# Kernel optimization log

Measured on AMD Instinct MI355X. Metric: run time of the kernel, lower is better.

The kernel has to match this reference:

```python
"""Hybrid bidirectional encoder block (DEPTH layers, post-norm DeepNorm trunk).

Each layer runs one mixer sub-layer on the residual stream h (BATCH, SEQ, D_MODEL).
A single combined input projection feeds two parallel branches:
  A: short gated convolution y = B * conv3(C * u), widened by a SiLU gate path.
  B: differential attention (two softmax maps per head, difference weighted by a
     learned lambda) with a symmetric ALiBi penalty -m_h*|t-s|, per-head RMSNorm,
     widened by a SiLU gate path.
Each branch is projected to D_MODEL, merged by per-channel sigmoid gates computed
from the input, and passed through one output projection. Residual update:
  r = alpha*h + mixer(h);  r = r + sigmoid(r W_g) * (p[i] W_p);  h = LayerNorm(r).
Inputs: x (BATCH, SEQ, D_MODEL), p (DEPTH, BATCH, SEQ, PLE_DIM) + parameters.
Output: (BATCH, SEQ, D_MODEL).
"""
import math
import jax, jax.numpy as jnp
from jax import lax
import numpy as np

D_MODEL = 1024
BATCH = 32
SEQ = 2048
DEPTH = 1

PLE_DIM = 256
CONV_WIDTH = 1024
CONV_K = 3
N_HEADS = 8
HEAD_DIM = 64
V_DIM = 2 * HEAD_DIM
ATTN_WIDTH = N_HEADS * V_DIM
QK_WIDTH = N_HEADS * 2 * HEAD_DIM
Q_BLOCK = 128
LN_EPS = 1e-5
RMS_EPS = 1e-5

BRANCH_COLS = (CONV_WIDTH, CONV_WIDTH, CONV_WIDTH, CONV_WIDTH,
               QK_WIDTH, QK_WIDTH, ATTN_WIDTH, ATTN_WIDTH,
               D_MODEL, D_MODEL)
TOTAL_COLS = sum(BRANCH_COLS)
SPLIT_POINTS = tuple(int(s) for s in np.cumsum(BRANCH_COLS)[:-1])


def alibi_slopes():
    return jnp.asarray(np.float32(2.0) ** (-8.0 * np.arange(1, N_HEADS + 1, dtype=np.float32) / N_HEADS))


def layer_norm(x, g, b):
    xf = x.astype(jnp.float32)
    mu = jnp.mean(xf, axis=-1, keepdims=True)
    xc = xf - mu
    var = jnp.mean(xc * xc, axis=-1, keepdims=True)
    y = xc * lax.rsqrt(var + LN_EPS) * g.astype(jnp.float32) + b.astype(jnp.float32)
    return y.astype(x.dtype)


def rms_norm(x, g):
    xf = x.astype(jnp.float32)
    y = xf * lax.rsqrt(jnp.mean(xf * xf, axis=-1, keepdims=True) + RMS_EPS) * g.astype(jnp.float32)
    return y.astype(x.dtype)


def short_conv_branch(u, c, bgate, z, conv_w, conv_b, w_proj):
    h = c * u
    h = lax.conv_general_dilated(
        h, conv_w[:, None, :], window_strides=(1,),
        padding=[(CONV_K // 2, CONV_K // 2)],
        dimension_numbers=("NWC", "WIO", "NWC"),
        feature_group_count=CONV_WIDTH) + conv_b
    y = bgate * h * jax.nn.silu(z)
    return y @ w_proj


def diff_attention_branch(q, k, v, z, lq1, lk1, lq2, lk2, subln_g, w_proj, slopes, lambda_init):
    bsz, seq, _ = q.shape
    q = q.reshape(bsz, seq, N_HEADS, 2, HEAD_DIM) * (HEAD_DIM ** -0.5)
    k = k.reshape(bsz, seq, N_HEADS, 2, HEAD_DIM)
    v = v.reshape(bsz, seq, N_HEADS, V_DIM)
    lam = (jnp.exp(jnp.sum(lq1.astype(jnp.float32) * lk1.astype(jnp.float32)))
           - jnp.exp(jnp.sum(lq2.astype(jnp.float32) * lk2.astype(jnp.float32)))
           + lambda_init)
    n_blocks = seq // Q_BLOCK
    q_blocks = q.reshape(bsz, n_blocks, Q_BLOCK, N_HEADS, 2, HEAD_DIM).transpose(1, 0, 2, 3, 4, 5)
    q_pos = jnp.arange(seq, dtype=jnp.int32).reshape(n_blocks, Q_BLOCK)
    k_pos = jnp.arange(seq, dtype=jnp.int32)

    def attend(args):
        qb, qp = args
        logits = jnp.einsum("bqhmd,bkhmd->bhmqk", qb, k).astype(jnp.float32)
        dist = jnp.abs(qp[:, None] - k_pos[None, :]).astype(jnp.float32)
        logits = logits - slopes[:, None, None, None] * dist
        probs = jax.nn.softmax(logits, axis=-1)
        weights = probs[:, :, 0] - lam * probs[:, :, 1]
        return jnp.einsum("bhqk,bkhe->bqhe", weights.astype(v.dtype), v)

    o = lax.map(attend, (q_blocks, q_pos))
    o = o.transpose(1, 0, 2, 3, 4).reshape(bsz, seq, N_HEADS, V_DIM)
    o = rms_norm(o, subln_g) * (1.0 - lambda_init)
    o = o.reshape(bsz, seq, ATTN_WIDTH) * jax.nn.silu(z)
    return o @ w_proj


def setup_inputs(seed: int = 0) -> dict:
    key = jax.random.key(seed)
    ks = jax.random.split(key, 17)
    beta = (8.0 * DEPTH) ** -0.25
    f32 = jnp.float32
    col_scale = jnp.concatenate([
        jnp.full((n,), s, dtype=f32) for n, s in zip(
            BRANCH_COLS, (beta, 1.0, 1.0, 1.0, 1.0, 1.0, beta, 1.0, 1.0, 1.0))])
    x = jax.random.normal(ks[0], (BATCH, SEQ, D_MODEL), f32)
    p = jax.random.normal(ks[1], (DEPTH, BATCH, SEQ, PLE_DIM), f32)
    w_in = jax.random.normal(ks[2], (DEPTH, D_MODEL, TOTAL_COLS), f32) * (D_MODEL ** -0.5) * col_scale
    conv_w = jax.random.normal(ks[3], (DEPTH, CONV_K, CONV_WIDTH), f32) * (CONV_K ** -0.5)
    conv_b = 0.01 * jax.random.normal(ks[4], (DEPTH, CONV_WIDTH), f32)
    w_proj_a = jax.random.normal(ks[5], (DEPTH, CONV_WIDTH, D_MODEL), f32) * (CONV_WIDTH ** -0.5) * beta
    lambda_q1 = 0.1 * jax.random.normal(ks[6], (DEPTH, HEAD_DIM), f32)
    lambda_k1 = 0.1 * jax.random.normal(ks[7], (DEPTH, HEAD_DIM), f32)
    lambda_q2 = 0.1 * jax.random.normal(ks[8], (DEPTH, HEAD_DIM), f32)
    lambda_k2 = 0.1 * jax.random.normal(ks[9], (DEPTH, HEAD_DIM), f32)
    subln_g = 1.0 + 0.01 * jax.random.normal(ks[10], (DEPTH, V_DIM), f32)
    w_proj_b = jax.random.normal(ks[11], (DEPTH, ATTN_WIDTH, D_MODEL), f32) * (ATTN_WIDTH ** -0.5) * beta
    w_out = jax.random.normal(ks[12], (DEPTH, D_MODEL, D_MODEL), f32) * (D_MODEL ** -0.5) * beta
    w_ple = jax.random.normal(ks[13], (DEPTH, PLE_DIM, D_MODEL), f32) * (PLE_DIM ** -0.5)
    w_ple_gate = jax.random.normal(ks[14], (DEPTH, D_MODEL, D_MODEL), f32) * (D_MODEL ** -0.5)
    ln_g = 1.0 + 0.01 * jax.random.normal(ks[15], (DEPTH, D_MODEL), f32)
    ln_b = 0.01 * jax.random.normal(ks[16], (DEPTH, D_MODEL), f32)
    return {"x": x, "p": p, "w_in": w_in, "conv_w": conv_w, "conv_b": conv_b,
            "w_proj_a": w_proj_a, "lambda_q1": lambda_q1, "lambda_k1": lambda_k1,
            "lambda_q2": lambda_q2, "lambda_k2": lambda_k2, "subln_g": subln_g,
            "w_proj_b": w_proj_b, "w_out": w_out, "w_ple": w_ple,
            "w_ple_gate": w_ple_gate, "ln_g": ln_g, "ln_b": ln_b}


def reference(x, p, w_in, conv_w, conv_b, w_proj_a, lambda_q1, lambda_k1, lambda_q2,
              lambda_k2, subln_g, w_proj_b, w_out, w_ple, w_ple_gate, ln_g, ln_b):
    alpha = (2.0 * DEPTH) ** 0.25
    slopes = alibi_slopes()
    h = x
    for i in range(DEPTH):
        lambda_init = 0.8 - 0.6 * math.exp(-0.3 * i)
        proj = h @ w_in[i]
        u, c, bg, za, q, k, v, zb, ga, gb = jnp.split(proj, SPLIT_POINTS, axis=-1)
        y_a = short_conv_branch(u, c, bg, za, conv_w[i], conv_b[i], w_proj_a[i])
        y_b = diff_attention_branch(q, k, v, zb, lambda_q1[i], lambda_k1[i], lambda_q2[i],
                                    lambda_k2[i], subln_g[i], w_proj_b[i], slopes, lambda_init)
        merged = jax.nn.sigmoid(ga) * y_a + jax.nn.sigmoid(gb) * y_b
        r = alpha * h + merged @ w_out[i]
        r = r + jax.nn.sigmoid(r @ w_ple_gate[i]) * (p[i] @ w_ple[i])
        h = layer_norm(r, ln_g[i], ln_b[i])
    return h
```

## Files before the change

### kernel.hip

```cpp
#include <hip/hip_runtime.h>
#include <cstdio>
#include <cstdint>
__device__ __forceinline__ int fresh_tid(int wave_s) { int l; asm volatile("v_mbcnt_lo_u32_b32 %0, -1, 0\n\tv_mbcnt_hi_u32_b32 %0, -1, %0" : "=v"(l)); return wave_s * 64 + l; }
namespace pg8 {
#define PG8_LAS __attribute__((address_space(3)))
typedef unsigned short bf16_t;
typedef short bf16x8 __attribute__((ext_vector_type(8)));
typedef float f32x4 __attribute__((ext_vector_type(4)));
typedef unsigned u32x4 __attribute__((ext_vector_type(4)));
constexpr int BM = 256, BK = 64, HALF = 128, HTB = HALF * BK * 2  , STAGE_BYTES = 8 * HTB, NXCD = 8, WGM = 8;

__host__ __device__ __forceinline__ int lds_byte(int r, int c) { const int st = (r >> 4) * 2 + (c >> 5), rr = r & 15, cc = c & 31, ob = rr * 64 + cc * 2; return st * 1024 + (ob ^ (((ob >> 9) & 1) << 5)); }
__host__ __device__ __forceinline__ void stage_rc(int b, int& R, int& C) { const int st = b / 1024, sb = b % 1024, swz = sb ^ (((sb >> 9) & 1) << 5); R = (st >> 1) * 16 + swz / 64; C = (st & 1) * 32 + (swz % 64) / 2; }
__host__ __device__ __forceinline__ int perm32(int rho) { const int n = rho >> 4, i = rho & 15; return 8 * (i >> 2) + 4 * n + (i & 3); }

struct Unit { int pm, pn, sel; };
struct Gemm { const bf16_t* A; const bf16_t* Bt; int M, N, K; const bf16_t* A2; const bf16_t* Bt2; };

struct StaticOrder {
    int nM, nN, nwg, G, c;
    __host__ __device__ void init(int M, int N, int G_, int c_) { nM = M / BM; nN = N / BM; nwg = nM * nN; G = G_; c = c_; }
    __host__ __device__ bool next(int i, Unit& u) const {
        const long L = (long)i * G + c; if (L >= nwg) return false;
        int wgid = (int)L; { const int q = nwg / NXCD, r = nwg % NXCD, xcd = wgid % NXCD, off = wgid / NXCD; wgid = (xcd < r ? xcd * (q + 1) : r * (q + 1) + (xcd - r) * q) + off; }
// ... 158 lines not shown
constexpr size_t WS_K = 5 * SLOT;
constexpr size_t WS_VT = 6 * SLOT;
constexpr size_t WS_SZB = 7 * SLOT;
constexpr size_t WS_END = 8 * SLOT;

constexpr int LDS_BYTES = 147456;

struct Args {
    const float* x; const float* p; const float* w_in; const float* conv_w; const float* conv_b; const float* w_proj_a;
    const float* lq1; const float* lk1; const float* lq2; const float* lk2; const float* subln_g; const float* w_proj_b;
    const float* w_out; const float* w_ple; const float* w_ple_gate; const float* ln_g; const float* ln_b;
    float* out; unsigned char* ws;
};

__device__ __forceinline__ unsigned f2bf(float f) { unsigned u = __builtin_bit_cast(unsigned, f); return (u + 0x7fffu + ((u >> 16) & 1u)) >> 16; }
__device__ __forceinline__ unsigned pk2(float lo, float hi) { return cvt_pk_bf16(lo, hi); }
__device__ __forceinline__ float bf_lo(unsigned u) { return __builtin_bit_cast(float, u << 16); }
__device__ __forceinline__ float bf_hi(unsigned u) { return __builtin_bit_cast(float, u & 0xffff0000u); }
__device__ __forceinline__ float sigmoidf_(float v) { return __builtin_amdgcn_rcpf(1.0f + __builtin_amdgcn_exp2f(-v * LOG2E)); }
__device__ __forceinline__ f32x4 sig4(f32x4 v) { return (f32x4){sigmoidf_(v[0]), sigmoidf_(v[1]), sigmoidf_(v[2]), sigmoidf_(v[3])}; }
__device__ __forceinline__ u32x4 pack8(f32x4 a, f32x4 b) { u32x4 w; w.x = pk2(a[0], a[1]); w.y = pk2(a[2], a[3]); w.z = pk2(b[0], b[1]); w.w = pk2(b[2], b[3]); return w; }
__device__ __forceinline__ void unpack8(u32x4 w, f32x4& a, f32x4& b) { a = (f32x4){bf_lo(w.x), bf_hi(w.x), bf_lo(w.y), bf_hi(w.y)}; b = (f32x4){bf_lo(w.z), bf_hi(w.z), bf_lo(w.w), bf_hi(w.w)}; }

struct PanelOrder {
    int panel, nN;
    __host__ __device__ bool next(int i, Unit& u) const { if (i >= nN) return false; u.pm = panel; u.pn = i; u.sel = 0; return true; }
    __device__ __forceinline__ void a_ready(const Unit&) const {}
    __device__ __forceinline__ void done(const Unit&) const {}
};
struct EpiProj {
    static constexpr bool PERM = true, AFTER_DRAIN = false, FUSED2 = false;
    bf16_t *hcu, *gap, *q, *k, *szb, *sga, *sgb;
    __device__ __forceinline__ void operator()(const f32x4 (&acc)[2][2][4][2], const Unit& u, int wr, int wc, int fr, int fq) const {
        const int row0 = u.pm * BM + wr * 64 + fr;
        if (u.pn < 16) {
            bf16_t* base = (wc < 2) ? hcu : gap;
            const int col = u.pn * 64 + (wc & 1) * 32 + 8 * fq;
#pragma unroll
            for (int ai = 0; ai < 2; ++ai)
#pragma unroll
                for (int m = 0; m < 4; ++m) {
                    f32x4 a0 = acc[ai][0][m][0], a1 = acc[ai][0][m][1], b0 = acc[ai][1][m][0], b1 = acc[ai][1][m][1];
                    if (wc >= 2) { b0 = b0 * sig4(b0); b1 = b1 * sig4(b1); }
                    *(u32x4*)(base + (size_t)(row0 + ai * HALF + m * 16) * DM + col) = pack8(a0 * b0, a1 * b1);
                }
        } else {
            const int t = (u.pn - 16) >> 2;
            bf16_t* base = sga;
            if (t < 3) base = q + (size_t)(t == 2 ? 3 : t) * (SLOT / 2);
            const int col = ((u.pn - 16) & 3) * 256 + wc * 32 + 8 * fq;
#pragma unroll
            for (int ai = 0; ai < 2; ++ai)
#pragma unroll
                for (int m = 0; m < 4; ++m)
#pragma unroll
                    for (int bj = 0; bj < 2; ++bj) {
                        f32x4 v0 = acc[ai][bj][m][0], v1 = acc[ai][bj][m][1];
                        if (t == 0) { v0 = v0 * QSCALE; v1 = v1 * QSCALE; }
                        else if (t == 2) { v0 = v0 * sig4(v0); v1 = v1 * sig4(v1); }
                        else if (t >= 3) { v0 = sig4(v0); v1 = sig4(v1); }
                        const unsigned row = (unsigned)(row0 + ai * HALF + m * 16), cc = (unsigned)(col + bj * HALF);
                        unsigned off = row * DM + cc;
                        if (t >= 3) off = (row >> 8) * 524288u + (unsigned)(t - 3) * 262144u + (row & 255u) * DM + cc;
                        if (t == 1) off = (((((row >> 11) * 8u + (cc >> 7)) * 2u + ((cc >> 6) & 1u)) * 32u + ((row & 2047u) >> 6)) * 64u + (row & 63u)) * 64u + (cc & 63u);
                        *(u32x4*)(base + off) = pack8(v0, v1);
                    }
        }
    }
};
struct EpiVT {
    static constexpr bool PERM = true, AFTER_DRAIN = false, FUSED2 = false;
    bf16_t* vT;
    __device__ __forceinline__ void operator()(const f32x4 (&acc)[2][2][4][2], const Unit& u, int wr, int wc, int fr, int fq) const {
        const int row0 = u.pm * BM + wr * 64 + fr;
        const int col0 = u.pn * BM + wc * 32 + 8 * fq;
        const int b = col0 >> 11;
#pragma unroll
        for (int ai = 0; ai < 2; ++ai)
#pragma unroll
            for (int m = 0; m < 4; ++m)
#pragma unroll
                for (int bj = 0; bj < 2; ++bj) {
                    const int row = row0 + ai * HALF + m * 16, s = (col0 & 2047) + bj * HALF;
                    *(u32x4*)(vT + ((size_t)(((b * 8 + (row >> 7)) * 32 + (s >> 6)) * 128 + (row & 127))) * 64 + (s & 63)) = pack8(acc[ai][bj][m][0], acc[ai][bj][m][1]);
                }
    }
};
struct EpiStore {
    static constexpr bool PERM = true, AFTER_DRAIN = false, FUSED2 = false;
    bf16_t* O; static constexpr int ldc = DM;
    __device__ __forceinline__ void operator()(const f32x4 (&acc)[2][2][4][2], const Unit& u, int wr, int wc, int fr, int fq) const {
        const int row0 = u.pm * BM + wr * 64 + fr, col0 = u.pn * BM + wc * 32 + 8 * fq;
#pragma unroll
        for (int ai = 0; ai < 2; ++ai)
#pragma unroll
            for (int m = 0; m < 4; ++m)
#pragma unroll
                for (int bj = 0; bj < 2; ++bj)
                    *(u32x4*)(O + (size_t)(row0 + ai * HALF + m * 16) * ldc + col0 + bj * HALF) = pack8(acc[ai][bj][m][0], acc[ai][bj][m][1]);
    }
};
template <int MODE> struct EpiGate {
    static constexpr bool PERM = true, AFTER_DRAIN = false, FUSED2 = false;
    const bf16_t* gate; bf16_t* O;
    __device__ __forceinline__ void operator()(const f32x4 (&acc)[2][2][4][2], const Unit& u, int wr, int wc, int fr, int fq) const {
        const int row0 = u.pm * BM + wr * 64 + fr, col0 = u.pn * BM + wc * 32 + 8 * fq;
        const unsigned gbase = (unsigned)u.pm * 524288u + (unsigned)MODE * 262144u + (unsigned)(wr * 64 + fr) * DM + (unsigned)col0;
        const unsigned obase = (unsigned)row0 * DM + (unsigned)col0;
        u32x4 gv[2][2][2], tv[2][2][2];
#define EG_LOAD(q) do { _Pragma("unroll") for (int ml = 0; ml < 2; ++ml) _Pragma("unroll") for (int bj = 0; bj < 2; ++bj) { const int ai = (q) >> 1, m = 2 * ((q) & 1) + ml; \
            gv[(q) & 1][ml][bj] = *(const u32x4*)(gate + gbase + (unsigned)(ai * HALF + m * 16) * DM + bj * HALF); \
            if (MODE == 1) tv[(q) & 1][ml][bj] = *(const u32x4*)(O + (obase + (unsigned)((ai * HALF + m * 16) * DM + bj * HALF))); } } while (0)
#define EG_PROC(q) do { _Pragma("unroll") for (int ml = 0; ml < 2; ++ml) _Pragma("unroll") for (int bj = 0; bj < 2; ++bj) { const int ai = (q) >> 1, m = 2 * ((q) & 1) + ml; \
            f32x4 g0, g1; unpack8(gv[(q) & 1][ml][bj], g0, g1); \
            f32x4 v0 = g0 * acc[ai][bj][m][0], v1 = g1 * acc[ai][bj][m][1]; \
            if (MODE == 1) { f32x4 t0, t1; unpack8(tv[(q) & 1][ml][bj], t0, t1); v0 = v0 + t0; v1 = v1 + t1; } \
            *(u32x4*)(O + (obase + (unsigned)((ai * HALF + m * 16) * DM + bj * HALF))) = pack8(v0, v1); } } while (0)
        EG_LOAD(0); EG_LOAD(1); EG_PROC(0); EG_LOAD(2); EG_PROC(1); EG_LOAD(3); EG_PROC(2); EG_PROC(3);
#undef EG_LOAD
#undef EG_PROC
    }
};
struct EpiMerge {
    static constexpr bool PERM = true, AFTER_DRAIN = false, FUSED2 = true;
    const bf16_t* gate; bf16_t* O;
    __device__ __forceinline__ void operator()(f32x4 (&acc)[2][2][4][2], const Unit& u, int wr, int wc, int fr, int fq) const {
        const int row0 = u.pm * BM + wr * 64 + fr, col0 = u.pn * BM + wc * 32 + 8 * fq;
        const unsigned gbase = (unsigned)u.pm * 524288u + (unsigned)(wr * 64 + fr) * DM + (unsigned)col0;
        const unsigned obase = (unsigned)row0 * DM + (unsigned)col0;
        u32x4 ga_[2][2][2], gb_[2][2][2];
#define EM_LOAD(q) do { _Pragma("unroll") for (int ml = 0; ml < 2; ++ml) _Pragma("unroll") for (int bj = 0; bj < 2; ++bj) { const int ai = (q) >> 1, m = 2 * ((q) & 1) + ml; \
            const unsigned go_ = gbase + (unsigned)((ai * HALF + m * 16) * DM + bj * HALF); \
            gb_[(q) & 1][ml][bj] = *(const u32x4*)(gate + go_ + 262144u); if (!u.sel) ga_[(q) & 1][ml][bj] = *(const u32x4*)(gate + go_); } } while (0)
#define EM_PROC(q) do { _Pragma("unroll") for (int ml = 0; ml < 2; ++ml) _Pragma("unroll") for (int bj = 0; bj < 2; ++bj) { const int ai = (q) >> 1, m = 2 * ((q) & 1) + ml; \
            f32x4 b0, b1; unpack8(gb_[(q) & 1][ml][bj], b0, b1); \
            if (!u.sel) { f32x4 a0, a1; unpack8(ga_[(q) & 1][ml][bj], a0, a1); \
                _Pragma("unroll") for (int i = 0; i < 4; ++i) { acc[ai][bj][m][0][i] *= a0[i] * __builtin_amdgcn_rcpf(__builtin_fmaxf(b0[i], 1e-30f)); acc[ai][bj][m][1][i] *= a1[i] * __builtin_amdgcn_rcpf(__builtin_fmaxf(b1[i], 1e-30f)); } } \
            else { *(u32x4*)(O + (obase + (unsigned)((ai * HALF + m * 16) * DM + bj * HALF))) = pack8(acc[ai][bj][m][0] * b0, acc[ai][bj][m][1] * b1); } } } while (0)
        EM_LOAD(0); EM_LOAD(1); EM_PROC(0); EM_LOAD(2); EM_PROC(1); EM_LOAD(3); EM_PROC(2); EM_PROC(3);
#undef EM_LOAD
#undef EM_PROC
    }
};
struct PanelOrder2 {
    int panel, nN;
    __host__ __device__ bool next(int i, Unit& u) const { if (i >= 2 * nN) return false; u.pm = panel; u.pn = i >> 1; u.sel = i & 1; return true; }
    __device__ __forceinline__ void a_ready(const Unit&) const {}
    __device__ __forceinline__ void done(const Unit&) const {}
};
struct EpiRes {
    static constexpr bool PERM = true, AFTER_DRAIN = false, FUSED2 = false;
    const float* x; float* r; bf16_t* rb;
    __device__ __forceinline__ void operator()(const f32x4 (&acc)[2][2][4][2], const Unit& u, int wr, int wc, int fr, int fq) const {
        const int row0 = u.pm * BM + wr * 64 + fr, col0 = u.pn * BM + wc * 32 + 8 * fq;
        const unsigned obase = (unsigned)row0 * DM + (unsigned)col0;
        f32x4 xs[2][2][2][2];
#define ER_LOAD(q) do { _Pragma("unroll") for (int ml = 0; ml < 2; ++ml) _Pragma("unroll") for (int bj = 0; bj < 2; ++bj) { const int ai = (q) >> 1, m = 2 * ((q) & 1) + ml; \
            const unsigned off = obase + (unsigned)((ai * HALF + m * 16) * DM + bj * HALF); \
            xs[(q) & 1][ml][bj][0] = *(const f32x4*)(x + off); xs[(q) & 1][ml][bj][1] = *(const f32x4*)(x + off + 4); } } while (0)
#define ER_PROC(q) do { _Pragma("unroll") for (int ml = 0; ml < 2; ++ml) _Pragma("unroll") for (int bj = 0; bj < 2; ++bj) { const int ai = (q) >> 1, m = 2 * ((q) & 1) + ml; \
            const unsigned off = obase + (unsigned)((ai * HALF + m * 16) * DM + bj * HALF); \
            const f32x4 v0 = xs[(q) & 1][ml][bj][0] * ALPHA + acc[ai][bj][m][0], v1 = xs[(q) & 1][ml][bj][1] * ALPHA + acc[ai][bj][m][1]; \
            *(u32x4*)(rb + off) = pack8(v0, v1); } } while (0)
        ER_LOAD(0); ER_LOAD(1); ER_PROC(0); ER_LOAD(2); ER_PROC(1); ER_LOAD(3); ER_PROC(2); ER_PROC(3);
#undef ER_LOAD
#undef ER_PROC
    }
};
struct EpiPle {
    static constexpr bool PERM = true, AFTER_DRAIN = false, FUSED2 = false;
    bf16_t* ple;
    __device__ __forceinline__ void operator()(const f32x4 (&acc)[2][2][4][2], const Unit& u, int wr, int wc, int fr, int fq) const {
        const int row0 = u.pm * BM + wr * 64 + fr, col0 = u.pn * BM + wc * 32 + 8 * fq;
        const unsigned obase = (unsigned)row0 * DM + (unsigned)col0;
        u32x4 ev[2][2][2];
#define EP_LOAD(q) do { _Pragma("unroll") for (int ml = 0; ml < 2; ++ml) _Pragma("unroll") for (int bj = 0; bj < 2; ++bj) { const int ai = (q) >> 1, m = 2 * ((q) & 1) + ml; \
            ev[(q) & 1][ml][bj] = *(const u32x4*)(ple + (obase + (unsigned)((ai * HALF + m * 16) * DM + bj * HALF))); } } while (0)
#define EP_PROC(q) do { _Pragma("unroll") for (int ml = 0; ml < 2; ++ml) _Pragma("unroll") for (int bj = 0; bj < 2; ++bj) { const int ai = (q) >> 1, m = 2 * ((q) & 1) + ml; \
            f32x4 e0, e1; unpack8(ev[(q) & 1][ml][bj], e0, e1); \
            *(u32x4*)(ple + (obase + (unsigned)((ai * HALF + m * 16) * DM + bj * HALF))) = pack8(sig4(acc[ai][bj][m][0]) * e0, sig4(acc[ai][bj][m][1]) * e1); } } while (0)
        EP_LOAD(0); EP_LOAD(1); EP_PROC(0); EP_LOAD(2); EP_PROC(1); EP_LOAD(3); EP_PROC(2); EP_PROC(3);
#undef EP_LOAD
#undef EP_PROC
    }
};

template <int CTRL> __device__ __forceinline__ float dppf(float v) { return __builtin_bit_cast(float, __builtin_amdgcn_update_dpp(0, __builtin_bit_cast(int, v), CTRL, 0xf, 0xf, true)); }
__device__ __forceinline__ float row16_sum(float v) { v += dppf<0xB1>(v); v += dppf<0x4E>(v); v += dppf<0x141>(v); v += dppf<0x140>(v); return v; }
__device__ __forceinline__ void swap16(float v, float& a, float& b) { a = v; b = v; asm volatile("s_nop 1\n\tv_permlane16_swap_b32 %0, %1\n\ts_nop 1" : "+v"(a), "+v"(b)); }
__device__ __forceinline__ void swap32(float v, float& a, float& b) { a = v; b = v; asm volatile("s_nop 1\n\tv_permlane32_swap_b32 %0, %1\n\ts_nop 1" : "+v"(a), "+v"(b)); }
__device__ __forceinline__ float xor16_sum(float v) { float a, b; swap16(v, a, b); return a + b; }
__device__ __forceinline__ float xor32_sum(float v) { float a, b; swap32(v, a, b); return a + b; }
__device__ __forceinline__ float xor32_max(float v) { float a, b; swap32(v, a, b); return __builtin_fmaxf(a, b); }
__device__ __forceinline__ float wave_sum(float v) { return xor32_sum(xor16_sum(row16_sum(v))); }
__device__ __forceinline__ void transpose_item(const float* W, int K, int N, bf16_t* WT, int k0, int n_src, int n_dst, LAS float* scr, int lane) {
#pragma unroll 8
    for (int i = 0; i < 32; ++i) { const int kk = 2 * i + (lane >> 5); scr[kk * 33 + (lane & 31)] = W[(size_t)(k0 + kk) * N + n_src + (lane & 31)]; }
    asm volatile("s_waitcnt lgkmcnt(0)" ::: "memory");
    const int c = lane & 7;
#pragma unroll
    for (int j = 0; j < 4; ++j) { const int n = (lane >> 3) + 8 * j; const LAS float* s = scr + (8 * c) * 33 + n;
        u32x4 o; o.x = pk2(s[0 * 33], s[1 * 33]); o.y = pk2(s[2 * 33], s[3 * 33]); o.z = pk2(s[4 * 33], s[5 * 33]); o.w = pk2(s[6 * 33], s[7 * 33]);
        *(u32x4*)(WT + (size_t)(n_dst + n) * K + k0 + 8 * c) = o; }
    asm volatile("s_waitcnt lgkmcnt(0)" ::: "memory");
}
__device__ __forceinline__ int win_colmap(int np) {
    if (np < 4096) { const int tile = np >> 8, half = (np >> 7) & 1, c = np & 127, which = c >> 6, ch = 64 * tile + (c & 63);
        const int base = half == 0 ? (which == 0 ? 0 : 2048) : (which == 0 ? 1024 : 3072); return base + ch; }
    if (np < 6144) return np;
    if (np < NMAIN) return np + 1024;
    return 6144 + (np - NMAIN);
}
__device__ __forceinline__ void cvt_rows(const float* src, bf16_t* dst, size_t n8, int gtid, int gthreads) {
    for (size_t i = gtid; i < n8; i += gthreads) {
        const f32x4 a = *(const f32x4*)(src + i * 8), b = *(const f32x4*)(src + i * 8 + 4);
        *(u32x4*)(dst + i * 8) = pack8(a, b);
    }
}

__device__ __forceinline__ int crow(int r, int hi) { return (r & 3) + 8 * (r >> 2) + 4 * hi; }
__device__ __forceinline__ float max3f(float a, float b, float c) { float r; asm("v_max3_f32 %0, %1, %2, %3" : "=v"(r) : "v"(a), "v"(b), "v"(c)); return r; }
constexpr int KSLOT = 16384, VSLOT = 16384, ATT_K = 0, ATT_V = 3 * KSLOT, ATT_X = 0, ATT_WS = 131072;
__device__ __forceinline__ void glds16(const void* g, LAS unsigned char* l) { __builtin_amdgcn_global_load_lds((const unsigned*)g, (LAS unsigned*)l, 16, 0, 0); }

__device__ __forceinline__ void attn_unit(LAS unsigned char* lds, const bf16_t* __restrict__ q, const bf16_t* __restrict__ k, const bf16_t* __restrict__ vT,
                                          const bf16_t* __restrict__ szb, bf16_t* __restrict__ o_out, const float* __restrict__ subln_g, float lam, int b, int h, int qb, int wave_s) {
    int tid_ = fresh_tid(wave_s);
    const int tid = tid_, lane = tid & 63, r32 = lane & 31, hi = lane >> 5; const int wid = __builtin_amdgcn_readfirstlane(tid >> 6);
    const int mp = wid >> 2, wq = wid & 3;
    const float m2 = __builtin_amdgcn_exp2f(-(float)(h + 1)) * LOG2E;
    LAS float* wsf = (LAS float*)(lds + ATT_WS) + wid * 64;
    const int T0 = qb * 128 + wq * 32, tpos = T0 + r32;
    const int krow = (r32 & 0x13) | ((r32 & 4) << 1) | ((r32 & 8) >> 1);
    const int kr = 8 * wid + (lane >> 3);
    const unsigned kgo = (unsigned)((b * 8 + h) * 2 * 32 * 4096 + kr * 64 + (((lane & 7) ^ ((kr >> 1) & 7)) * 8));
    const unsigned vgo = (unsigned)((b * 8 + h) * 32 * 8192 + kr * 64 + (((lane & 7) ^ ((kr >> 1) & 7)) * 8));
    LAS unsigned char* kdst = lds + ATT_K + wid * 1024;
    LAS unsigned char* vdst = lds + ATT_V + wid * 1024;
#define DMA_K(tile, slot) do { const unsigned o_ = kgo + (unsigned)(tile) * 4096; glds16(k + o_, kdst + (slot) * KSLOT); glds16(k + o_ + 32 * 4096, kdst + (slot) * KSLOT + 8192); } while (0)
#define DMA_V(tile, slot) do { const unsigned o_ = vgo + (unsigned)(tile) * 8192; glds16(vT + o_, vdst + (slot) * VSLOT); glds16(vT + o_ + 4096, vdst + (slot) * VSLOT + 8192); } while (0)
#define TILE(j) ((2 * qb + (j)) & 31)
    int koffs[4], voffs[4];
    { const int fk = (krow >> 1) & 7, fv = (r32 >> 1) & 7;
#pragma unroll
      for (int i = 0; i < 4; ++i) { koffs[i] = mp * 8192 + krow * 128 + (((2 * i + hi) ^ fk) << 4); voffs[i] = r32 * 128 + (((2 * i + hi) ^ fv) << 4); } }
    const unsigned m2hi = f2bf(m2), m2lo = f2bf(m2 - __builtin_bit_cast(float, m2hi << 16));
    u32x4 kx0w = {0u, 0u, 0u, 0u}, kx1w = {0u, 0u, 0u, 0u}, qxw = {0u, 0u, 0u, 0u};
    if (hi == 0) {
        const unsigned s0 = f2bf((float)krow), s1 = f2bf((float)(krow + 32)), tr = f2bf((float)r32);
        kx0w.x = (m2hi | (m2lo << 16)) ^ 0x80008000u; kx0w.y = s0 | (s0 << 16);
        kx1w.x = kx0w.x; kx1w.y = s1 | (s1 << 16);
        qxw.x = tr | (tr << 16); qxw.y = m2hi | (m2lo << 16);
    }
    const bf16x8 kx0 = __builtin_bit_cast(bf16x8, kx0w), kx1 = __builtin_bit_cast(bf16x8, kx1w);

    asm volatile("s_waitcnt lgkmcnt(0)\n\ts_barrier" ::: "memory");
    bf16x8 qr[4];
    {
        const bf16_t* qp = q + (size_t)(b * SEQ + tpos) * DM + h * 128 + mp * 64 + hi * 8;
#pragma unroll
        for (int d0 = 0; d0 < 4; ++d0) qr[d0] = *(const bf16x8*)(qp + 16 * d0);
    }
    DMA_K(TILE(0), 0); DMA_K(TILE(1), 1); DMA_V(TILE(0), 0); DMA_K(TILE(2), 2); DMA_V(TILE(1), 1);
    f32x16 o[4];
#pragma unroll
    for (int d0 = 0; d0 < 4; ++d0)
#pragma unroll
        for (int r = 0; r < 16; ++r) o[d0][r] = 0.f;
    float mref = -1e30f, l = 0.f;
    float cstA = 0.f, cstB = 0.f; bool diagA = false, diagB = false;
    f32x16 A0, A1, B0, B1;
    const f32x16 zero16 = {0.f, 0.f, 0.f, 0.f, 0.f, 0.f, 0.f, 0.f, 0.f, 0.f, 0.f, 0.f, 0.f, 0.f, 0.f, 0.f};
#define ATT_SIDE(QX, CST, DIAG, jn) do { \
        const int S0_ = 64 * TILE(jn); u32x4 qs_ = qxw; \
        if (S0_ + 63 <= T0) { CST = -m2 * (float)(T0 - S0_); DIAG = false; } \
        else if (S0_ >= T0 + 31) { CST = -m2 * (float)(S0_ - T0); DIAG = false; qs_.x ^= 0x80008000u; qs_.y ^= 0x80008000u; } \
        else { CST = 0.f; DIAG = true; qs_.x = 0u; qs_.y = 0u; } \
        QX = __builtin_bit_cast(bf16x8, qs_); } while (0)
#define ATT_KREAD(KF, jn) do { const LAS unsigned char* kb_ = lds + ATT_K + ((jn) % 3) * KSLOT; \
        _Pragma("unroll") for (int d0 = 0; d0 < 4; ++d0) { KF[2 * d0] = *(const LAS bf16x8*)(kb_ + koffs[d0]); KF[2 * d0 + 1] = *(const LAS bf16x8*)(kb_ + koffs[d0] + 4096); } } while (0)
#define ATT_QKM(N0, N1, KF, QX) do { \
        N0 = __builtin_amdgcn_mfma_f32_32x32x16_bf16(kx0, QX, zero16, 0, 0, 0); N1 = __builtin_amdgcn_mfma_f32_32x32x16_bf16(kx1, QX, zero16, 0, 0, 0); \
        _Pragma("unroll") for (int d0 = 0; d0 < 4; ++d0) { \
            N0 = __builtin_amdgcn_mfma_f32_32x32x16_bf16(KF[2 * d0], qr[d0], N0, 0, 0, 0); N1 = __builtin_amdgcn_mfma_f32_32x32x16_bf16(KF[2 * d0 + 1], qr[d0], N1, 0, 0, 0); } } while (0)
#define ATT_ROWMAX(RM, X0, X1) do { float a_ = max3f(X0[0], X0[1], X1[0]), b_ = max3f(X0[2], X0[3], X1[1]); a_ = max3f(a_, X1[2], X1[3]); \
        _Pragma("unroll") for (int r = 4; r < 16; r += 4) { a_ = max3f(a_, X0[r], X0[r + 1]); b_ = max3f(b_, X0[r + 2], X0[r + 3]); a_ = max3f(a_, X1[r], X1[r + 1]); b_ = max3f(b_, X1[r + 2], X1[r + 3]); } \
        RM = max3f(a_, b_, b_); } while (0)
#define SB_ __builtin_amdgcn_sched_barrier(0)
#define EXPCH(X, base, n) do { _Pragma("unroll") for (int r = (base); r < (base) + (n); ++r) X[r] = __builtin_amdgcn_exp2f(X[r] - sub_); } while (0)
#define VREAD(VF, ks) do { _Pragma("unroll") for (int d0 = 0; d0 < 4; ++d0) VF[d0] = *(const LAS bf16x8*)(vb_ + voffs[ks] + d0 * 4096); } while (0)
#define PVG(ks, VF, d0, SUMST, MAXST) do { o[d0] = __builtin_amdgcn_mfma_f32_32x32x16_bf16(pa_[ks], VF[d0], o[d0], 0, 0, 0); SUMST; MAXST; SB_; } while (0)
#define ATT_STEP(C0, C1, CCST, CDIAG, RMC, N0, N1, NCST, NDIAG, RMN, j, HN) do { \
        if (CDIAG) { const float dts_ = (float)(tpos - 64 * TILE(j) - 8 * hi); \
            _Pragma("unroll") for (int r = 0; r < 16; ++r) { const float c_ = (float)(16 * (r >> 3) + (r & 7)); \
                C0[r] = __builtin_fmaf(-m2, __builtin_fabsf(dts_ - c_), C0[r]); C1[r] = __builtin_fmaf(-m2, __builtin_fabsf(dts_ - (c_ + 32.f)), C1[r]); } \
            float rm2_; ATT_ROWMAX(rm2_, C0, C1); RMC = xor32_max(rm2_); } \
        if (__any(RMC > mref + 8.0f)) { \
            const float mnew_ = __builtin_fmaxf(mref, RMC); const float f_ = __builtin_amdgcn_exp2f(mref - mnew_); \
            l *= f_; mref = mnew_; \
            if (hi == 0) wsf[r32] = f_; \
            asm volatile("s_waitcnt lgkmcnt(0)" ::: "memory"); \
            _Pragma("unroll") for (int r = 0; r < 16; ++r) { const float fr_ = wsf[crow(r, hi)]; \
                _Pragma("unroll") for (int d0 = 0; d0 < 4; ++d0) o[d0][r] *= fr_; } } \
        const float sub_ = mref - CCST; \
        bf16x8 kf_[8]; bf16x8 qx_ = qr[0]; \
        if (HN) { ATT_SIDE(qx_, NCST, NDIAG, (j) + 1); ATT_KREAD(kf_, (j) + 1); asm volatile("" ::: "memory"); } \
        bf16x8 pa_[4]; u32x4 w_; \
        SB_; \
        if (HN) N0 = __builtin_amdgcn_mfma_f32_32x32x16_bf16(kx0, qx_, zero16, 0, 0, 0); EXPCH(C0, 0, 3); SB_; \
        if (HN) N1 = __builtin_amdgcn_mfma_f32_32x32x16_bf16(kx1, qx_, zero16, 0, 0, 0); EXPCH(C0, 3, 3); SB_; \
        if (HN) N0 = __builtin_amdgcn_mfma_f32_32x32x16_bf16(kf_[0], qr[0], N0, 0, 0, 0); EXPCH(C0, 6, 3); SB_; \
        if (HN) N1 = __builtin_amdgcn_mfma_f32_32x32x16_bf16(kf_[1], qr[0], N1, 0, 0, 0); EXPCH(C0, 9, 3); SB_; \
        if (HN) N0 = __builtin_amdgcn_mfma_f32_32x32x16_bf16(kf_[2], qr[1], N0, 0, 0, 0); EXPCH(C0, 12, 4); SB_; \
        if ((j) + 3 < 32) { DMA_K(TILE((j) + 3), (j) % 3); } SB_; \
        if (HN) N1 = __builtin_amdgcn_mfma_f32_32x32x16_bf16(kf_[3], qr[1], N1, 0, 0, 0); EXPCH(C1, 0, 3); \
          w_.x = pk2(C0[0], C0[1]); w_.y = pk2(C0[2], C0[3]); w_.z = pk2(C0[4], C0[5]); w_.w = pk2(C0[6], C0[7]); pa_[0] = __builtin_bit_cast(bf16x8, w_); SB_; \
        if (HN) N0 = __builtin_amdgcn_mfma_f32_32x32x16_bf16(kf_[4], qr[2], N0, 0, 0, 0); EXPCH(C1, 3, 3); \
          w_.x = pk2(C0[8], C0[9]); w_.y = pk2(C0[10], C0[11]); w_.z = pk2(C0[12], C0[13]); w_.w = pk2(C0[14], C0[15]); pa_[1] = __builtin_bit_cast(bf16x8, w_); SB_; \
        if (HN) N1 = __builtin_amdgcn_mfma_f32_32x32x16_bf16(kf_[5], qr[2], N1, 0, 0, 0); EXPCH(C1, 6, 3); SB_; \
        if (HN) N0 = __builtin_amdgcn_mfma_f32_32x32x16_bf16(kf_[6], qr[3], N0, 0, 0, 0); EXPCH(C1, 9, 3); \
          w_.x = pk2(C1[0], C1[1]); w_.y = pk2(C1[2], C1[3]); w_.z = pk2(C1[4], C1[5]); w_.w = pk2(C1[6], C1[7]); pa_[2] = __builtin_bit_cast(bf16x8, w_); SB_; \
        if (HN) N1 = __builtin_amdgcn_mfma_f32_32x32x16_bf16(kf_[7], qr[3], N1, 0, 0, 0); EXPCH(C1, 12, 4); \
          w_.x = pk2(C1[8], C1[9]); w_.y = pk2(C1[10], C1[11]); w_.z = pk2(C1[12], C1[13]); w_.w = pk2(C1[14], C1[15]); pa_[3] = __builtin_bit_cast(bf16x8, w_); SB_; \
        if ((j) < 29) asm volatile("s_waitcnt vmcnt(4) lgkmcnt(0)\n\ts_barrier" ::: "memory"); \
        else asm volatile("s_waitcnt vmcnt(0) lgkmcnt(0)\n\ts_barrier" ::: "memory"); \
        __builtin_amdgcn_s_setprio(1); \
        { const LAS unsigned char* vb_ = lds + ATT_V + ((j) % 3) * VSLOT; \
          bf16x8 vfa_[4], vfb_[4]; float ls_ = 0.f, ma_ = -3.0e38f; \
          VREAD(vfa_, 0); VREAD(vfb_, 1); asm volatile("" ::: "memory"); SB_; \
          PVG(0, vfa_, 0, ls_ += C0[0] + C0[1], if (HN) ma_ = max3f(ma_, N0[0], N0[1])); \
          PVG(0, vfa_, 1, ls_ += C0[2] + C0[3], if (HN) ma_ = max3f(ma_, N0[2], N0[3])); \
          PVG(0, vfa_, 2, ls_ += C0[4] + C0[5], if (HN) ma_ = max3f(ma_, N0[4], N0[5])); \
          PVG(0, vfa_, 3, ls_ += C0[6] + C0[7], if (HN) ma_ = max3f(ma_, N0[6], N0[7])); \
          VREAD(vfa_, 2); asm volatile("" ::: "memory"); SB_; \
          PVG(1, vfb_, 0, ls_ += C0[8] + C0[9], if (HN) ma_ = max3f(ma_, N0[8], N0[9])); \
          PVG(1, vfb_, 1, ls_ += C0[10] + C0[11], if (HN) ma_ = max3f(ma_, N0[10], N0[11])); \
          PVG(1, vfb_, 2, ls_ += C0[12] + C0[13], if (HN) ma_ = max3f(ma_, N0[12], N0[13])); \
          PVG(1, vfb_, 3, ls_ += C0[14] + C0[15], if (HN) ma_ = max3f(ma_, N0[14], N0[15])); \
          VREAD(vfb_, 3); asm volatile("" ::: "memory"); SB_; \
          if ((j) + 2 < 32) { DMA_V(TILE((j) + 2), ((j) + 2) % 3); } SB_; \
          PVG(2, vfa_, 0, ls_ += C1[0] + C1[1], if (HN) ma_ = max3f(ma_, N1[0], N1[1])); \
          PVG(2, vfa_, 1, ls_ += C1[2] + C1[3], if (HN) ma_ = max3f(ma_, N1[2], N1[3])); \
          PVG(2, vfa_, 2, ls_ += C1[4] + C1[5], if (HN) ma_ = max3f(ma_, N1[4], N1[5])); \
          PVG(2, vfa_, 3, ls_ += C1[6] + C1[7], if (HN) ma_ = max3f(ma_, N1[6], N1[7])); \
          PVG(3, vfb_, 0, ls_ += C1[8] + C1[9], if (HN) ma_ = max3f(ma_, N1[8], N1[9])); \
          PVG(3, vfb_, 1, ls_ += C1[10] + C1[11], if (HN) ma_ = max3f(ma_, N1[10], N1[11])); \
          PVG(3, vfb_, 2, ls_ += C1[12] + C1[13], if (HN) ma_ = max3f(ma_, N1[12], N1[13])); \
          PVG(3, vfb_, 3, ls_ += C1[14] + C1[15], if (HN) ma_ = max3f(ma_, N1[14], N1[15])); \
          l += ls_; if (HN) RMN = xor32_max(ma_) + NCST; } \
        __builtin_amdgcn_s_setprio(0); \
        if ((j) < 29) asm volatile("s_waitcnt vmcnt(4) lgkmcnt(0)\n\ts_barrier" ::: "memory"); \
        else asm volatile("s_waitcnt vmcnt(0) lgkmcnt(0)\n\ts_barrier" ::: "memory"); \
    } while (0)

    asm volatile("s_waitcnt vmcnt(4)\n\ts_barrier" ::: "memory");
    float rmA = 0.f, rmB = 0.f;
    { bf16x8 kf0_[8]; bf16x8 qx0_; ATT_SIDE(qx0_, cstA, diagA, 0); ATT_KREAD(kf0_, 0); ATT_QKM(A0, A1, kf0_, qx0_);
      float rm_; ATT_ROWMAX(rm_, A0, A1); rmA = xor32_max(rm_) + cstA; }
    asm volatile("s_waitcnt lgkmcnt(0)\n\ts_barrier" ::: "memory");
    if (mp == 1) asm volatile("s_barrier" ::: "memory");
#pragma unroll 1
    for (int jj = 0; jj < 30; jj += 2) {
        ATT_STEP(A0, A1, cstA, diagA, rmA, B0, B1, cstB, diagB, rmB, jj, 1);
        ATT_STEP(B0, B1, cstB, diagB, rmB, A0, A1, cstA, diagA, rmA, jj + 1, 1);
    }
    ATT_STEP(A0, A1, cstA, diagA, rmA, B0, B1, cstB, diagB, rmB, 30, 1);
    ATT_STEP(B0, B1, cstB, diagB, rmB, A0, A1, cstA, diagA, rmA, 31, 0);
    if (mp == 0) asm volatile("s_barrier" ::: "memory");
#undef ATT_STEP
#undef SB_
#undef EXPCH
#undef VREAD
#undef PVG
#undef ATT_QKM
#undef ATT_KREAD
#undef ATT_SIDE
#undef ATT_ROWMAX
#undef DMA_K
#undef DMA_V
#undef TILE
    const int fr_row = 16 * mp + (lane >> 4), fr_col = 4 * (lane & 15);
    u32x2 zA[4], zB[4];
    {
        const bf16_t* zp = szb + (size_t)(b * SEQ + T0 + fr_row) * DM + h * 128 + fr_col;
#pragma unroll
        for (int i = 0; i < 4; ++i) { zA[i] = *(const u32x2*)(zp + (size_t)(4 * i) * DM); zB[i] = *(const u32x2*)(zp + (size_t)(4 * i) * DM + 64); }
    }
    l = xor32_sum(l);
    if (hi == 0) wsf[32 + r32] = l;
    asm volatile("s_waitcnt lgkmcnt(0)" ::: "memory");
    LAS float* xch = (LAS float*)(lds + ATT_X) + wid * 4096;
    const float msc = mp == 0 ? 1.0f : -lam;
#pragma unroll
    for (int r = 0; r < 16; ++r) {
        const float rl = __builtin_amdgcn_rcpf(wsf[32 + crow(r, hi)]) * msc;
#pragma unroll
        for (int d0 = 0; d0 < 4; ++d0) xch[crow(r, hi) * 128 + 32 * d0 + r32] = o[d0][r] * rl;
    }
    asm volatile("s_waitcnt lgkmcnt(0)\n\ts_barrier" ::: "memory");
    {
        const LAS float* xa = (const LAS float*)(lds + ATT_X) + wq * 4096, * xb_ = xa + 4 * 4096;
        bf16_t* op = o_out + (size_t)(b * SEQ + T0 + fr_row) * DM + h * 128 + fr_col;
        const f32x4 gA = *(const f32x4*)(subln_g + fr_col) * (1.0f - LAMBDA_INIT), gB = *(const f32x4*)(subln_g + 64 + fr_col) * (1.0f - LAMBDA_INIT);
#pragma unroll
        for (int i = 0; i < 4; ++i) {
            const int ro = (fr_row + 4 * i) * 128 + fr_col;
            const f32x4 ya = *(const LAS f32x4*)(xa + ro) + *(const LAS f32x4*)(xb_ + ro), yb = *(const LAS f32x4*)(xa + ro + 64) + *(const LAS f32x4*)(xb_ + ro + 64);
            float ss = (ya[0] * ya[0] + ya[1] * ya[1]) + (ya[2] * ya[2] + ya[3] * ya[3]) + (yb[0] * yb[0] + yb[1] * yb[1]) + (yb[2] * yb[2] + yb[3] * yb[3]);
            ss = row16_sum(ss);
            const float rs = __builtin_amdgcn_rsqf(ss * (1.0f / 128.0f) + RMS_EPS);
            const f32x4 za = (f32x4){bf_lo(zA[i].x), bf_hi(zA[i].x), bf_lo(zA[i].y), bf_hi(zA[i].y)}, zb = (f32x4){bf_lo(zB[i].x), bf_hi(zB[i].x), bf_lo(zB[i].y), bf_hi(zB[i].y)};
            const f32x4 va = ya * rs * gA * za, vb = yb * rs * gB * zb;
            u32x2 wa, wb; wa.x = pk2(va[0], va[1]); wa.y = pk2(va[2], va[3]); wb.x = pk2(vb[0], vb[1]); wb.y = pk2(vb[2], vb[3]);
            *(u32x2*)(op + (size_t)(4 * i) * DM) = wa; *(u32x2*)(op + (size_t)(4 * i) * DM + 64) = wb;
        }
    }
}

__global__ void __launch_bounds__(512, 2) fwd_mega(Args a) {
    extern __shared__ __attribute__((aligned(16))) unsigned char lds_raw[];
    LAS unsigned char* lds = (LAS unsigned char*)lds_raw;
    cg::grid_group grid = cg::this_grid();
    const int G = gridDim.x, bx = blockIdx.x;
    const int wave_s = __builtin_amdgcn_readfirstlane((int)(threadIdx.x >> 6));
#define FRESH_TID() const int tid_l = fresh_tid(wave_s); const int tid = tid_l, lane = tid & 63; const int wave = __builtin_amdgcn_readfirstlane(tid >> 6); (void)lane; (void)wave
    const int vcu = (G % 8 == 0) ? (bx % 8) * (G / 8) + bx / 8 : bx;
    unsigned char* ws = a.ws;
    bf16_t* Wt = (bf16_t*)(ws + WS_WIN); bf16_t* Wa_t = (bf16_t*)(ws + WS_WA); bf16_t* Wb_t = (bf16_t*)(ws + WS_WB); bf16_t* Wo_t = (bf16_t*)(ws + WS_WOUT);
    bf16_t* Wg_t = (bf16_t*)(ws + WS_WG); bf16_t* Wp_t = (bf16_t*)(ws + WS_WPLE); bf16_t* pb = (bf16_t*)(ws + WS_PB);
    bf16_t* xb = (bf16_t*)(ws + WS_XB); bf16_t* obuf = xb;
    bf16_t* hcu = (bf16_t*)(ws + WS_HCU);
    bf16_t* gap = (bf16_t*)(ws + WS_GAP); bf16_t* rb = gap;
    bf16_t* qbuf = (bf16_t*)(ws + WS_Q); float* rbuf = (float*)(ws + WS_Q); bf16_t* merged = qbuf;
    bf16_t* kbuf = (bf16_t*)(ws + WS_K);
    bf16_t* vT = (bf16_t*)(ws + WS_VT);
    bf16_t* szb = (bf16_t*)(ws + WS_SZB); bf16_t* ple = szb;
    bf16_t* sga = (bf16_t*)a.out; bf16_t* sgb = sga + (size_t)TOK * DM;

    {
        FRESH_TID();
        const int gthreads = G * 512, gtid = vcu * 512 + tid;
        cvt_rows(a.x, xb, (size_t)TOK * DM / 8, gtid, gthreads);
        LAS float* scr = (LAS float*)(lds + wave * 16384);
        const int gw = vcu * 8 + wave, NGW = G * 8;
        constexpr int I_IN = 16 * 320, I_SQ = 16 * 32, I_PLE = 4 * 32, NITEMS = I_IN + 4 * I_SQ + I_PLE;
        for (int it = gw; it < NITEMS; it += NGW) {
            int r = it;
            if (r < I_IN) { const int kb = r / 320, nb = r % 320; transpose_item(a.w_in, 1024, 10240, Wt, 64 * kb, win_colmap(32 * nb), 32 * nb, scr, lane); continue; } r -= I_IN;
            if (r < 4 * I_SQ) { const int w = r / I_SQ, rr = r % I_SQ, kb = rr / 32, nb = rr % 32;
                const float* src = w == 0 ? a.w_proj_a : w == 1 ? a.w_proj_b : w == 2 ? a.w_out : a.w_ple_gate;
                bf16_t* dst = w == 0 ? Wa_t : w == 1 ? Wb_t : w == 2 ? Wo_t : Wg_t;
                transpose_item(src, 1024, 1024, dst, 64 * kb, 32 * nb, 32 * nb, scr, lane); continue; } r -= 4 * I_SQ;
            { const int kb = r / 32, nb = r % 32; transpose_item(a.w_ple, 256, 1024, Wp_t, 64 * kb, 32 * nb, 32 * nb, scr, lane); }
        }
    }
    grid.sync();

#ifndef P1_REP
#define P1_REP 1
#endif
#pragma unroll 1
    for (int rep1 = 0; rep1 < P1_REP; ++rep1) {
#if !defined(ONLY_G) || ONLY_G == 1
    {
        Gemm g{xb, Wt, TOK, NMAIN, DM, nullptr, nullptr}; StaticOrder S; S.init(TOK, NMAIN, G, bx);
        EpiProj E{hcu, gap, qbuf, kbuf, szb, sga, sgb};
        gemm_phase<EpiProj, StaticOrder, true, true>(lds, g, S, E, wave_s);
    }
#endif
#if !defined(ONLY_G) || ONLY_G == 2
    {
        Gemm g{Wt + (size_t)NMAIN * DM, xb, 1024, TOK, DM, nullptr, nullptr}; StaticOrder S; S.init(1024, TOK, G, bx);
        EpiVT E{vT};
        gemm_phase<EpiVT, StaticOrder, true, true>(lds, g, S, E, wave_s);
    }
#endif
    }
    grid.sync();

#define PANEL_SEAM() do { asm volatile("s_waitcnt vmcnt(0)" ::: "memory"); __syncthreads(); __builtin_amdgcn_fence(__ATOMIC_ACQUIRE, "agent"); } while (0)
    float lam;
    { FRESH_TID();
      const float s1 = wave_sum(a.lq1[lane] * a.lk1[lane]), s2 = wave_sum(a.lq2[lane] * a.lk2[lane]);
      lam = __builtin_bit_cast(float, __builtin_amdgcn_readfirstlane(__builtin_bit_cast(int, __expf(s1) - __expf(s2) + LAMBDA_INIT))); }
#pragma unroll 1
    for (int panel = vcu; panel < TOK / BM; panel += G) {
        {
            FRESH_TID();
            const int t0 = panel * BM;
            cvt_rows(a.p + (size_t)t0 * PLE, pb + (size_t)t0 * PLE, (size_t)BM * PLE / 8, tid, 512);
            for (int i = tid; i < (BM / 2) * (DM / 8); i += 512) {
                const int t = t0 + 2 * (i >> 7), c8 = (i & 127) * 8, s = t & (SEQ - 1);
                const size_t off = (size_t)t * DM + c8;
                const u32x4 z4 = {0u, 0u, 0u, 0u};
                const u32x4 r1 = *(const u32x4*)(hcu + off), r2 = *(const u32x4*)(hcu + off + DM);
                const u32x4 r0 = s > 0 ? *(const u32x4*)(hcu + off - DM) : z4, r3 = s + 2 < SEQ ? *(const u32x4*)(hcu + off + 2 * DM) : z4;
                const u32x4 g0r = *(const u32x4*)(gap + off), g1r = *(const u32x4*)(gap + off + DM);
                f32x4 h0a, h0b, h1a, h1b, h2a, h2b, h3a, h3b, ga, gb, gc, gd;
                unpack8(r0, h0a, h0b); unpack8(r1, h1a, h1b); unpack8(r2, h2a, h2b); unpack8(r3, h3a, h3b); unpack8(g0r, ga, gb); unpack8(g1r, gc, gd);
                const f32x4 w0a = *(const f32x4*)(a.conv_w + c8), w0b = *(const f32x4*)(a.conv_w + c8 + 4);
                const f32x4 w1a = *(const f32x4*)(a.conv_w + DM + c8), w1b = *(const f32x4*)(a.conv_w + DM + c8 + 4);
                const f32x4 w2a = *(const f32x4*)(a.conv_w + 2 * DM + c8), w2b = *(const f32x4*)(a.conv_w + 2 * DM + c8 + 4);
                const f32x4 cba = *(const f32x4*)(a.conv_b + c8), cbb = *(const f32x4*)(a.conv_b + c8 + 4);
                *(u32x4*)(gap + off) = pack8(ga * (w0a * h0a + w1a * h1a + w2a * h2a + cba), gb * (w0b * h0b + w1b * h1b + w2b * h2b + cbb));
                *(u32x4*)(gap + off + DM) = pack8(gc * (w0a * h1a + w1a * h2a + w2a * h3a + cba), gd * (w0b * h1b + w1b * h2b + w2b * h3b + cbb));
            }
        }
#pragma unroll 1
        for (int un = 0; un < 16; ++un)
            attn_unit(lds, qbuf, kbuf, vT, szb, obuf, a.subln_g, lam, panel >> 3, un >> 1, 2 * (panel & 7) + (un & 1), wave_s);
        PANEL_SEAM();
        const PanelOrder S4{panel, DM / BM};
        { Gemm g{gap, Wa_t, TOK, DM, DM, obuf, Wb_t}; const PanelOrder2 S2{panel, DM / BM}; EpiMerge E{sga, merged}; gemm_phase<EpiMerge, PanelOrder2, true, true>(lds, g, S2, E, wave_s); }
        PANEL_SEAM();
        { Gemm g{merged, Wo_t, TOK, DM, DM, nullptr, nullptr}; EpiRes E{a.x, rbuf, rb}; gemm_phase<EpiRes, PanelOrder, true, true>(lds, g, S4, E, wave_s); }
        { Gemm g{pb, Wp_t, TOK, DM, PLE, nullptr, nullptr}; EpiStore E{ple}; gemm_phase<EpiStore, PanelOrder, true, true>(lds, g, S4, E, wave_s); }
        PANEL_SEAM();
        { Gemm g{rb, Wg_t, TOK, DM, DM, nullptr, nullptr}; EpiPle E{ple}; gemm_phase<EpiPle, PanelOrder, true, true>(lds, g, S4, E, wave_s); }
        PANEL_SEAM();
        {
            FRESH_TID();
            f32x4 gg[4], bb[4];
#pragma unroll
            for (int j = 0; j < 4; ++j) { gg[j] = *((const f32x4*)a.ln_g + lane + 64 * j); bb[j] = *((const f32x4*)a.ln_b + lane + 64 * j); }
#pragma unroll 1
            for (int rr = wave; rr < BM; rr += 8) {
                const int m = panel * BM + rr;
                const u32x2* xr = (const u32x2*)(rb + (size_t)m * DM) + lane; const u32x2* dr = (const u32x2*)(ple + (size_t)m * DM) + lane;
                f32x4 v[4]; float s_ = 0.f;
#pragma unroll
                for (int j = 0; j < 4; ++j) { const u32x2 a_ = xr[64 * j], d_ = dr[64 * j];
                    v[j] = (f32x4){bf_lo(a_.x) + bf_lo(d_.x), bf_hi(a_.x) + bf_hi(d_.x), bf_lo(a_.y) + bf_lo(d_.y), bf_hi(a_.y) + bf_hi(d_.y)}; s_ += (v[j].x + v[j].y) + (v[j].z + v[j].w); }
                const float mean = wave_sum(s_) * (1.f / DM); float s2 = 0.f;
#pragma unroll
                for (int j = 0; j < 4; ++j) { v[j] = v[j] - mean; s2 += (v[j].x * v[j].x + v[j].y * v[j].y) + (v[j].z * v[j].z + v[j].w * v[j].w); }
                const float rstd = __builtin_amdgcn_rsqf(wave_sum(s2) * (1.f / DM) + LN_EPS);
                f32x4* orow = (f32x4*)(a.out + (size_t)m * DM) + lane;
#pragma unroll
                for (int j = 0; j < 4; ++j) orow[64 * j] = v[j] * rstd * gg[j] + bb[j];
            }
        }
        PANEL_SEAM();
    }
#undef PANEL_SEAM
}

extern "C" void kernel_launch(void* const* d_in, const int* in_sizes, int n_in, void* d_out, int out_size, void* d_ws, size_t ws_size, hipStream_t stream) {
    static int grid = 0;
    if (grid == 0) {
        if (n_in != 17 || in_sizes[0] != TOK * DM || out_size != TOK * DM || ws_size < WS_END) { fprintf(stderr, "kernel_launch: unexpected shapes (n_in %d, in0 %d, out %d, ws %zu)\n", n_in, n_in > 0 ? in_sizes[0] : -1, out_size, ws_size); grid = -1; return; }
        int dev = 0, cus = 0, per_cu = 0;
        (void)hipGetDevice(&dev); (void)hipDeviceGetAttribute(&cus, hipDeviceAttributeMultiprocessorCount, dev);
        if (hipFuncSetAttribute((const void*)fwd_mega, hipFuncAttributeMaxDynamicSharedMemorySize, LDS_BYTES) != hipSuccess) { fprintf(stderr, "kernel_launch: hipFuncSetAttribute failed\n"); grid = -1; return; }
        if (hipOccupancyMaxActiveBlocksPerMultiprocessor(&per_cu, (const void*)fwd_mega, 512, LDS_BYTES) != hipSuccess || per_cu < 1) { fprintf(stderr, "kernel_launch: occupancy query says %d\n", per_cu); per_cu = 1; }
        (void)hipGetLastError();
        grid = cus * per_cu;
    }
    if (grid < 0) return;
    Args a{};
    a.x = (const float*)d_in[0]; a.p = (const float*)d_in[1]; a.w_in = (const float*)d_in[2]; a.conv_w = (const float*)d_in[3]; a.conv_b = (const float*)d_in[4];
    a.w_proj_a = (const float*)d_in[5]; a.lq1 = (const float*)d_in[6]; a.lk1 = (const float*)d_in[7]; a.lq2 = (const float*)d_in[8]; a.lk2 = (const float*)d_in[9];
    a.subln_g = (const float*)d_in[10]; a.w_proj_b = (const float*)d_in[11]; a.w_out = (const float*)d_in[12]; a.w_ple = (const float*)d_in[13]; a.w_ple_gate = (const float*)d_in[14];
    a.ln_g = (const float*)d_in[15]; a.ln_b = (const float*)d_in[16];
    a.out = (float*)d_out; a.ws = (unsigned char*)d_ws;
    void* args[] = {&a};
    hipError_t e = hipLaunchCooperativeKernel((const void*)fwd_mega, dim3(grid), dim3(512), args, LDS_BYTES, stream);
    if (e != hipSuccess) fprintf(stderr, "kernel_launch: cooperative launch failed: %s (grid %d)\n", hipGetErrorString(e), grid);
}
```

Before: 3.374 ms.

## Skip negligible P·V tiles in attention and hoist PLE conversion to prologue

Within the attention loop, a wave-uniform check skips the V reads and P·V MFMAs for a key tile whenever every row's max is more than 150 below the running max, since under ALiBi those probabilities underflow. The next-tile row-max is moved out of the P·V section into a separate ATT_ROWMAX pass, and the V DMA is issued before the PV block so it still runs when the block is skipped. The per-panel conversion of p to bf16 moves into the grid-wide prologue conversion pass. This trades a little extra reduction work and earlier V prefetch for skipping far-off tiles, which drops their exact-zero-ish contributions.

New measurement: 3.234 ms. -4.1%, faster.

```diff
diff --git a/kernel.hip b/kernel.hip
--- a/kernel.hip
+++ b/kernel.hip
@@ -484,6 +484,7 @@
             asm volatile("s_waitcnt lgkmcnt(0)" ::: "memory"); \
             _Pragma("unroll") for (int r = 0; r < 16; ++r) { const float fr_ = wsf[crow(r, hi)]; \
                 _Pragma("unroll") for (int d0 = 0; d0 < 4; ++d0) o[d0][r] *= fr_; } } \
+        const bool skip_ = __all(RMC < mref - 150.0f);     \
         const float sub_ = mref - CCST; \
         bf16x8 kf_[8]; bf16x8 qx_ = qr[0]; \
         if (HN) { ATT_SIDE(qx_, NCST, NDIAG, (j) + 1); ATT_KREAD(kf_, (j) + 1); asm volatile("" ::: "memory"); } \
@@ -507,29 +508,30 @@
         if ((j) < 29) asm volatile("s_waitcnt vmcnt(4) lgkmcnt(0)\n\ts_barrier" ::: "memory"); \
         else asm volatile("s_waitcnt vmcnt(0) lgkmcnt(0)\n\ts_barrier" ::: "memory"); \
         __builtin_amdgcn_s_setprio(1); \
-        { const LAS unsigned char* vb_ = lds + ATT_V + ((j) % 3) * VSLOT; \
+        if ((j) + 2 < 32) { DMA_V(TILE((j) + 2), ((j) + 2) % 3); } \
+        if (!skip_) { const LAS unsigned char* vb_ = lds + ATT_V + ((j) % 3) * VSLOT; \
           bf16x8 vfa_[4], vfb_[4]; float ls_ = 0.f, ma_ = -3.0e38f; \
           VREAD(vfa_, 0); VREAD(vfb_, 1); asm volatile("" ::: "memory"); SB_; \
-          PVG(0, vfa_, 0, ls_ += C0[0] + C0[1], if (HN) ma_ = max3f(ma_, N0[0], N0[1])); \
-          PVG(0, vfa_, 1, ls_ += C0[2] + C0[3], if (HN) ma_ = max3f(ma_, N0[2], N0[3])); \
-          PVG(0, vfa_, 2, ls_ += C0[4] + C0[5], if (HN) ma_ = max3f(ma_, N0[4], N0[5])); \
-          PVG(0, vfa_, 3, ls_ += C0[6] + C0[7], if (HN) ma_ = max3f(ma_, N0[6], N0[7])); \
+          PVG(0, vfa_, 0, ls_ += C0[0] + C0[1], (void)0); \
+          PVG(0, vfa_, 1, ls_ += C0[2] + C0[3], (void)0); \
+          PVG(0, vfa_, 2, ls_ += C0[4] + C0[5], (void)0); \
+          PVG(0, vfa_, 3, ls_ += C0[6] + C0[7], (void)0); \
           VREAD(vfa_, 2); asm volatile("" ::: "memory"); SB_; \
-          PVG(1, vfb_, 0, ls_ += C0[8] + C0[9], if (HN) ma_ = max3f(ma_, N0[8], N0[9])); \
-          PVG(1, vfb_, 1, ls_ += C0[10] + C0[11], if (HN) ma_ = max3f(ma_, N0[10], N0[11])); \
-          PVG(1, vfb_, 2, ls_ += C0[12] + C0[13], if (HN) ma_ = max3f(ma_, N0[12], N0[13])); \
-          PVG(1, vfb_, 3, ls_ += C0[14] + C0[15], if (HN) ma_ = max3f(ma_, N0[14], N0[15])); \
+          PVG(1, vfb_, 0, ls_ += C0[8] + C0[9], (void)0); \
+          PVG(1, vfb_, 1, ls_ += C0[10] + C0[11], (void)0); \
+          PVG(1, vfb_, 2, ls_ += C0[12] + C0[13], (void)0); \
+          PVG(1, vfb_, 3, ls_ += C0[14] + C0[15], (void)0); \
           VREAD(vfb_, 3); asm volatile("" ::: "memory"); SB_; \
-          if ((j) + 2 < 32) { DMA_V(TILE((j) + 2), ((j) + 2) % 3); } SB_; \
-          PVG(2, vfa_, 0, ls_ += C1[0] + C1[1], if (HN) ma_ = max3f(ma_, N1[0], N1[1])); \
-          PVG(2, vfa_, 1, ls_ += C1[2] + C1[3], if (HN) ma_ = max3f(ma_, N1[2], N1[3])); \
-          PVG(2, vfa_, 2, ls_ += C1[4] + C1[5], if (HN) ma_ = max3f(ma_, N1[4], N1[5])); \
-          PVG(2, vfa_, 3, ls_ += C1[6] + C1[7], if (HN) ma_ = max3f(ma_, N1[6], N1[7])); \
-          PVG(3, vfb_, 0, ls_ += C1[8] + C1[9], if (HN) ma_ = max3f(ma_, N1[8], N1[9])); \
-          PVG(3, vfb_, 1, ls_ += C1[10] + C1[11], if (HN) ma_ = max3f(ma_, N1[10], N1[11])); \
-          PVG(3, vfb_, 2, ls_ += C1[12] + C1[13], if (HN) ma_ = max3f(ma_, N1[12], N1[13])); \
-          PVG(3, vfb_, 3, ls_ += C1[14] + C1[15], if (HN) ma_ = max3f(ma_, N1[14], N1[15])); \
-          l += ls_; if (HN) RMN = xor32_max(ma_) + NCST; } \
+          PVG(2, vfa_, 0, ls_ += C1[0] + C1[1], (void)0); \
+          PVG(2, vfa_, 1, ls_ += C1[2] + C1[3], (void)0); \
+          PVG(2, vfa_, 2, ls_ += C1[4] + C1[5], (void)0); \
+          PVG(2, vfa_, 3, ls_ += C1[6] + C1[7], (void)0); \
+          PVG(3, vfb_, 0, ls_ += C1[8] + C1[9], (void)0); \
+          PVG(3, vfb_, 1, ls_ += C1[10] + C1[11], (void)0); \
+          PVG(3, vfb_, 2, ls_ += C1[12] + C1[13], (void)0); \
+          PVG(3, vfb_, 3, ls_ += C1[14] + C1[15], (void)0); \
+          l += ls_; } \
+        if (HN) { float rmn_; ATT_ROWMAX(rmn_, N0, N1); RMN = xor32_max(rmn_) + NCST; } \
         __builtin_amdgcn_s_setprio(0); \
         if ((j) < 29) asm volatile("s_waitcnt vmcnt(4) lgkmcnt(0)\n\ts_barrier" ::: "memory"); \
         else asm volatile("s_waitcnt vmcnt(0) lgkmcnt(0)\n\ts_barrier" ::: "memory"); \
@@ -623,6 +625,7 @@
         FRESH_TID();
         const int gthreads = G * 512, gtid = vcu * 512 + tid;
         cvt_rows(a.x, xb, (size_t)TOK * DM / 8, gtid, gthreads);
+        cvt_rows(a.p, pb, (size_t)TOK * PLE / 8, gtid, gthreads);
         LAS float* scr = (LAS float*)(lds + wave * 16384);
         const int gw = vcu * 8 + wave, NGW = G * 8;
         constexpr int I_IN = 16 * 320, I_SQ = 16 * 32, I_PLE = 4 * 32, NITEMS = I_IN + 4 * I_SQ + I_PLE;
@@ -670,7 +673,6 @@
         {
             FRESH_TID();
             const int t0 = panel * BM;
-            cvt_rows(a.p + (size_t)t0 * PLE, pb + (size_t)t0 * PLE, (size_t)BM * PLE / 8, tid, 512);
             for (int i = tid; i < (BM / 2) * (DM / 8); i += 512) {
                 const int t = t0 + 2 * (i >> 7), c8 = (i & 127) * 8, s = t & (SEQ - 1);
                 const size_t off = (size_t)t * DM + c8;
```
